# Optimization experiments

Hardware: AMD Instinct MI355X
Metric: run time of the kernel (lower is better)

## Reference

```python
"""Hybrid bidirectional encoder trunk (parallel head groups, Hymba-style) applied to two request groups
with shared weights.

Inputs:
  x_prompt (BATCH, SEQ, D_MODEL), x_sample (DEC_BATCH, DEC_SEQ, D_MODEL)
  meta_tokens (N_META, D_MODEL) prepended to every sequence, dropped from outputs.
Each of DEPTH layers:
  h += 0.5 * SwiGLU1(RMSNorm(h))                                   (macaron half-step)
  u  = RMSNorm(h) @ w_in   -> [q | k | v | conv_B | conv_C | conv_h]
  attention head group: GQA, per-head RMS q/k norm, 2-D axial rotary, bidirectional, 128-query blocks
  conv head group: B * dwconv3_centred(C * h)
  h += concat(per-head RMSNorm(attn), per-group RMSNorm(conv)) @ w_out
  h += 0.5 * SwiGLU2(RMSNorm(h))                                   (macaron half-step)
Final RMSNorm. Outputs: y_prompt (BATCH, SEQ, D_MODEL), y_sample (DEC_BATCH, DEC_SEQ, D_MODEL).
"""
import jax, jax.numpy as jnp
from jax import lax

D_MODEL = 1024
BATCH = 4
SEQ = 4096
DEPTH = 4
DEC_BATCH = 8
DEC_SEQ = 8192

N_META = 16
GRID_W = 64
HEAD_DIM = 64
ATTN_WIDTH = 512
N_Q_HEADS = ATTN_WIDTH // HEAD_DIM
N_KV_HEADS = 2
KV_GROUP = N_Q_HEADS // N_KV_HEADS
KV_WIDTH = N_KV_HEADS * HEAD_DIM
CONV_WIDTH = D_MODEL - ATTN_WIDTH
CONV_GROUPS = CONV_WIDTH // HEAD_DIM
D_FF = 2816
Q_BLOCK = 128
ROPE_THETA = 10000.0
ROPE_PAIRS_AXIS = HEAD_DIM // 4
EPS = 1e-6
IN_WIDTH = ATTN_WIDTH + 2 * KV_WIDTH + 3 * CONV_WIDTH
SPLIT_POINTS = (ATTN_WIDTH,
                ATTN_WIDTH + KV_WIDTH,
                ATTN_WIDTH + 2 * KV_WIDTH,
                ATTN_WIDTH + 2 * KV_WIDTH + CONV_WIDTH,
                ATTN_WIDTH + 2 * KV_WIDTH + 2 * CONV_WIDTH)


def rms_norm(x, g):
    xf = x.astype(jnp.float32)
    y = xf * lax.rsqrt(jnp.mean(xf * xf, axis=-1, keepdims=True) + EPS)
    return (y * g.astype(jnp.float32)).astype(x.dtype)


def group_rms_norm(x, g, n_groups):
    b, l, w = x.shape
    xf = x.astype(jnp.float32).reshape(b, l, n_groups, w // n_groups)
    y = xf * lax.rsqrt(jnp.mean(xf * xf, axis=-1, keepdims=True) + EPS)
    return (y.reshape(b, l, w) * g.astype(jnp.float32)).astype(x.dtype)


def swiglu(x, w_gate, w_up, w_down):
    return (jax.nn.silu(x @ w_gate) * (x @ w_up)) @ w_down


def rope_tables(n_tokens):
    rows = n_tokens // GRID_W
    row = jnp.repeat(jnp.arange(rows, dtype=jnp.float32), GRID_W)
    col = jnp.tile(jnp.arange(GRID_W, dtype=jnp.float32), rows)
    row = jnp.concatenate([jnp.zeros((N_META,), jnp.float32), row])
    col = jnp.concatenate([jnp.zeros((N_META,), jnp.float32), col])
    freqs = ROPE_THETA ** (-jnp.arange(ROPE_PAIRS_AXIS, dtype=jnp.float32) / ROPE_PAIRS_AXIS)
    ang = jnp.concatenate([row[:, None] * freqs, col[:, None] * freqs], axis=-1)
    return jnp.cos(ang), jnp.sin(ang)


def apply_rope(x, cos, sin):
    b, l, h, d = x.shape
    xf = x.astype(jnp.float32).reshape(b, l, h, d // 2, 2)
    x0, x1 = xf[..., 0], xf[..., 1]
    c = cos[None, :, None, :]
    s = sin[None, :, None, :]
    out = jnp.stack([x0 * c - x1 * s, x0 * s + x1 * c], axis=-1)
    return out.reshape(b, l, h, d).astype(x.dtype)


def attend(qb, k, v):
    s = jnp.einsum("bqhgd,bkhd->bhgqk", qb, k, preferred_element_type=jnp.float32)
    p = jax.nn.softmax(s * (HEAD_DIM ** -0.5), axis=-1).astype(v.dtype)
    return jnp.einsum("bhgqk,bkhd->bqhgd", p, v)


def attention_group(a_q, a_k, a_v, q_gain, k_gain, cos, sin):
    b, l, _ = a_q.shape
    q = rms_norm(a_q.reshape(b, l, N_Q_HEADS, HEAD_DIM), q_gain)
    k = rms_norm(a_k.reshape(b, l, N_KV_HEADS, HEAD_DIM), k_gain)
    v = a_v.reshape(b, l, N_KV_HEADS, HEAD_DIM)
    q = apply_rope(q, cos, sin).reshape(b, l, N_KV_HEADS, KV_GROUP, HEAD_DIM)
    k = apply_rope(k, cos, sin)
    o_meta = attend(q[:, :N_META], k, v).reshape(b, N_META, ATTN_WIDTH)
    n = l - N_META
    n_blk = n // Q_BLOCK
    q_blocks = q[:, N_META:].reshape(b, n_blk, Q_BLOCK, N_KV_HEADS, KV_GROUP, HEAD_DIM)
    q_blocks = jnp.moveaxis(q_blocks, 1, 0)
    o = lax.map(lambda qb: attend(qb, k, v), q_blocks)
    o = jnp.moveaxis(o, 0, 1).reshape(b, n, ATTN_WIDTH)
    return jnp.concatenate([o_meta, o], axis=1)


def conv_group(c_b, c_c, c_h, w, bias):
    u = c_c * c_h
    up = jnp.pad(u, ((0, 0), (1, 1), (0, 0)))
    y = up[:, :-2] * w[0] + up[:, 1:-1] * w[1] + up[:, 2:] * w[2] + bias
    return c_b * y


def trunk(x, meta_tokens, ffn1_norm, ffn1_w_gate, ffn1_w_up, ffn1_w_down, mix_norm, w_in,
          q_norm, k_norm, conv_w, conv_b, attn_out_norm, conv_out_norm, w_out,
          ffn2_norm, ffn2_w_gate, ffn2_w_up, ffn2_w_down, final_norm):
    b, n, d = x.shape
    meta = jnp.broadcast_to(meta_tokens[None].astype(x.dtype), (b, N_META, d))
    h = jnp.concatenate([meta, x], axis=1)
    cos, sin = rope_tables(n)
    for l in range(DEPTH):
        h = h + 0.5 * swiglu(rms_norm(h, ffn1_norm[l]), ffn1_w_gate[l], ffn1_w_up[l], ffn1_w_down[l])
        u = rms_norm(h, mix_norm[l]) @ w_in[l]
        a_q, a_k, a_v, c_b, c_c, c_h = jnp.split(u, SPLIT_POINTS, axis=-1)
        y_att = attention_group(a_q, a_k, a_v, q_norm[l], k_norm[l], cos, sin)
        y_conv = conv_group(c_b, c_c, c_h, conv_w[l], conv_b[l])
        y_att = group_rms_norm(y_att, attn_out_norm[l], N_Q_HEADS)
        y_conv = group_rms_norm(y_conv, conv_out_norm[l], CONV_GROUPS)
        h = h + jnp.concatenate([y_att, y_conv], axis=-1) @ w_out[l]
        h = h + 0.5 * swiglu(rms_norm(h, ffn2_norm[l]), ffn2_w_gate[l], ffn2_w_up[l], ffn2_w_down[l])
    return rms_norm(h[:, N_META:], final_norm)


def setup_inputs(seed: int = 0) -> dict:
    key = jax.random.key(seed)
    ks = jax.random.split(key, 24)
    f32 = jnp.float32

    def nrm(k, shape, scale):
        return jax.random.normal(k, shape, f32) * scale

    def gain(k, shape):
        return 1.0 + 0.01 * jax.random.normal(k, shape, f32)

    return {
        "x_prompt": nrm(ks[0], (BATCH, SEQ, D_MODEL), 1.0),
        "x_sample": nrm(ks[1], (DEC_BATCH, DEC_SEQ, D_MODEL), 1.0),
        "meta_tokens": nrm(ks[2], (N_META, D_MODEL), 1.0),
        "ffn1_norm": gain(ks[3], (DEPTH, D_MODEL)),
        "ffn1_w_gate": nrm(ks[4], (DEPTH, D_MODEL, D_FF), D_MODEL ** -0.5),
        "ffn1_w_up": nrm(ks[5], (DEPTH, D_MODEL, D_FF), D_MODEL ** -0.5),
        "ffn1_w_down": nrm(ks[6], (DEPTH, D_FF, D_MODEL), D_FF ** -0.5),
        "mix_norm": gain(ks[7], (DEPTH, D_MODEL)),
        "w_in": nrm(ks[8], (DEPTH, D_MODEL, IN_WIDTH), D_MODEL ** -0.5),
        "q_norm": gain(ks[9], (DEPTH, HEAD_DIM)),
        "k_norm": gain(ks[10], (DEPTH, HEAD_DIM)),
        "conv_w": nrm(ks[11], (DEPTH, 3, CONV_WIDTH), 3 ** -0.5),
        "conv_b": nrm(ks[12], (DEPTH, CONV_WIDTH), 0.01),
        "attn_out_norm": gain(ks[13], (DEPTH, ATTN_WIDTH)),
        "conv_out_norm": gain(ks[14], (DEPTH, CONV_WIDTH)),
        "w_out": nrm(ks[15], (DEPTH, D_MODEL, D_MODEL), D_MODEL ** -0.5),
        "ffn2_norm": gain(ks[16], (DEPTH, D_MODEL)),
        "ffn2_w_gate": nrm(ks[17], (DEPTH, D_MODEL, D_FF), D_MODEL ** -0.5),
        "ffn2_w_up": nrm(ks[18], (DEPTH, D_MODEL, D_FF), D_MODEL ** -0.5),
        "ffn2_w_down": nrm(ks[19], (DEPTH, D_FF, D_MODEL), D_FF ** -0.5),
        "final_norm": gain(ks[20], (D_MODEL,)),
    }


def reference(x_prompt, x_sample, meta_tokens, ffn1_norm, ffn1_w_gate, ffn1_w_up, ffn1_w_down,
              mix_norm, w_in, q_norm, k_norm, conv_w, conv_b, attn_out_norm, conv_out_norm, w_out,
              ffn2_norm, ffn2_w_gate, ffn2_w_up, ffn2_w_down, final_norm):
    y_prompt = trunk(x_prompt, meta_tokens, ffn1_norm, ffn1_w_gate, ffn1_w_up, ffn1_w_down,
                     mix_norm, w_in, q_norm, k_norm, conv_w, conv_b, attn_out_norm, conv_out_norm,
                     w_out, ffn2_norm, ffn2_w_gate, ffn2_w_up, ffn2_w_down, final_norm)
    y_sample = trunk(x_sample, meta_tokens, ffn1_norm, ffn1_w_gate, ffn1_w_up, ffn1_w_down,
                     mix_norm, w_in, q_norm, k_norm, conv_w, conv_b, attn_out_norm, conv_out_norm,
                     w_out, ffn2_norm, ffn2_w_gate, ffn2_w_up, ffn2_w_down, final_norm)
    return (y_prompt, y_sample)
```

## Files before the change

kernel.hip:

```cpp
#include <hip/hip_runtime.h>
#include <hip/hip_cooperative_groups.h>
#include <hip/hip_bf16.h>
#include <cstdio>
#include <cstdint>
#include <cmath>
namespace cg = cooperative_groups;
namespace pg8 {
#define PG8_LAS __attribute__((address_space(3)))
typedef unsigned short bf16_t;
typedef short bf16x8 __attribute__((ext_vector_type(8)));
typedef float f32x4 __attribute__((ext_vector_type(4)));
typedef unsigned u32x4 __attribute__((ext_vector_type(4)));
constexpr int BM = 256, BK = 64, HALF = 128, HTB = HALF * BK * 2  , STAGE_BYTES = 8 * HTB, NXCD = 8, WGM = 8;

__host__ __device__ __forceinline__ int lds_byte(int r, int c) { const int st = (r >> 4) * 2 + (c >> 5), rr = r & 15, cc = c & 31, ob = rr * 64 + cc * 2; return st * 1024 + (ob ^ (((ob >> 9) & 1) << 5)); }
__host__ __device__ __forceinline__ void stage_rc(int b, int& R, int& C) { const int st = b / 1024, sb = b % 1024, swz = sb ^ (((sb >> 9) & 1) << 5); R = (st >> 1) * 16 + swz / 64; C = (st & 1) * 32 + (swz % 64) / 2; }
__host__ __device__ __forceinline__ int perm32(int rho) { const int n = rho >> 4, i = rho & 15; return 8 * (i >> 2) + 4 * n + (i & 3); }

struct Unit { int pm, pn; };
struct Gemm { const bf16_t* A; const bf16_t* Bt; int M, N, K; };

struct StaticOrder {
    int nM, nN, nwg, G, c;
    __host__ __device__ void init(int M, int N, int G_, int c_) { nM = M / BM; nN = N / BM; nwg = nM * nN; G = G_; c = c_; }
    __host__ __device__ bool next(int i, Unit& u) const {
        const long L = (long)i * G + c; if (L >= nwg) return false;
        int wgid = (int)L; { const int q = nwg / NXCD, r = nwg % NXCD, xcd = wgid % NXCD, off = wgid / NXCD; wgid = (xcd < r ? xcd * (q + 1) : r * (q + 1) + (xcd - r) * q) + off; }
        const int nig = WGM * nN, gid = wgid / nig, fm = gid * WGM, gsz = (nM - fm) < WGM ? (nM - fm) : WGM;
        u.pm = fm + ((wgid % nig) % gsz); u.pn = (wgid % nig) / gsz; return true;
    }
    __device__ __forceinline__ void a_ready(const Unit&) const {}
    __device__ __forceinline__ void done(const Unit&) const {}
};

__device__ __forceinline__ unsigned cvt_pk_bf16(float lo, float hi) { unsigned r; asm volatile("v_cvt_pk_bf16_f32 %0, %1, %2" : "=v"(r) : "v"(lo), "v"(hi)); return r; }
constexpr float RMS_EPS = 1e-6f;
__device__ __forceinline__ float row_rstd(const float* stats, int row, int fq) {
    const f32x4 a = *(const f32x4*)(stats + (size_t)row * 16 + 4 * fq);
    float t = (a[0] + a[1]) + (a[2] + a[3]);
    t += __shfl_xor(t, 16); t += __shfl_xor(t, 32);
    return rsqrtf(t * (1.0f / 1024.0f) + RMS_EPS);
}
#define EPI_RS8(rsv) float rsv[8]; _Pragma("unroll") for (int ai_ = 0; ai_ < 2; ++ai_) _Pragma("unroll") for (int m_ = 0; m_ < 4; ++m_) rsv[ai_ * 4 + m_] = row_rstd(stats, row0 + ai_ * HALF + m_ * 16, fq); asm volatile("" ::: "memory")
#define EPI_FENCE() asm volatile("" ::: "memory")
__device__ __forceinline__ float silu_f(float x) { return x * __builtin_amdgcn_rcpf(1.0f + __builtin_amdgcn_exp2f(-1.4426950408889634f * x)); }
__device__ __forceinline__ u32x4 pack8(const f32x4 a, const f32x4 b) { u32x4 w; w.x = cvt_pk_bf16(a[0], a[1]); w.y = cvt_pk_bf16(a[2], a[3]); w.z = cvt_pk_bf16(b[0], b[1]); w.w = cvt_pk_bf16(b[2], b[3]); return w; }

struct EpiGateUp {
    static constexpr bool PERM = true, AFTER_DRAIN = false;
    bf16_t* O; const float* stats; int ldo;
    __device__ __forceinline__ void operator()(const f32x4 (&acc)[2][2][4][2], const Unit& u, int wr, int wc, int fr_in, int fq_in) const {
        int fr = fr_in, fq = fq_in; asm volatile("" : "+v"(fr), "+v"(fq));
        const int row0 = u.pm * BM + wr * 64 + fr, col0 = u.pn * 128 + wc * 32 + 8 * fq;
        EPI_RS8(rsv);
#pragma unroll
        for (int ai = 0; ai < 2; ++ai)
#pragma unroll
            for (int m = 0; m < 4; ++m) { const int row = row0 + ai * HALF + m * 16; const float rs = rsv[ai * 4 + m];
                f32x4 o0, o1;
#pragma unroll
                for (int e = 0; e < 4; ++e) { o0[e] = silu_f(acc[ai][0][m][0][e] * rs) * (acc[ai][1][m][0][e] * rs); o1[e] = silu_f(acc[ai][0][m][1][e] * rs) * (acc[ai][1][m][1][e] * rs); }
                *(u32x4*)(O + (size_t)row * ldo + col0) = pack8(o0, o1); EPI_FENCE(); }
    }
};
struct EpiResid {
    static constexpr bool PERM = true, AFTER_DRAIN = false;
    bf16_t* HB; float* stats; float scale;
    __device__ __forceinline__ void operator()(const f32x4 (&acc)[2][2][4][2], const Unit& u, int wr, int wc, int fr_in, int fq_in) const {
        int fr = fr_in, fq = fq_in; asm volatile("" : "+v"(fr), "+v"(fq));
        const int row0 = u.pm * BM + wr * 64 + fr, col0 = u.pn * BM + wc * 32 + 8 * fq;
#pragma unroll
        for (int ai = 0; ai < 2; ++ai)
#pragma unroll
            for (int m = 0; m < 4; ++m) { const int row = row0 + ai * HALF + m * 16; float ss = 0.f;
#pragma unroll
                for (int bj = 0; bj < 2; ++bj) { u32x4* hp = (u32x4*)(HB + (size_t)row * 1024 + col0 + bj * HALF);
                    const u32x4 w = *hp; f32x4 h0, h1;
                    h0[0] = __uint_as_float(w.x << 16); h0[1] = __uint_as_float(w.x & 0xffff0000u); h0[2] = __uint_as_float(w.y << 16); h0[3] = __uint_as_float(w.y & 0xffff0000u);
                    h1[0] = __uint_as_float(w.z << 16); h1[1] = __uint_as_float(w.z & 0xffff0000u); h1[2] = __uint_as_float(w.w << 16); h1[3] = __uint_as_float(w.w & 0xffff0000u);
                    h0 = h0 + acc[ai][bj][m][0] * scale; h1 = h1 + acc[ai][bj][m][1] * scale;
                    *hp = pack8(h0, h1);
                    ss += ((h0[0] * h0[0] + h0[1] * h0[1]) + (h0[2] * h0[2] + h0[3] * h0[3])) + ((h1[0] * h1[0] + h1[1] * h1[1]) + (h1[2] * h1[2] + h1[3] * h1[3])); }
                ss += __shfl_xor(ss, 16); ss += __shfl_xor(ss, 32);
                if (fq == 0) stats[(size_t)row * 16 + u.pn * 4 + wc] = ss; EPI_FENCE(); }
    }
};
__device__ __forceinline__ int kv_row(int row) {
    if (row < 16384) return row + 64 * (row >> 12);
    if (row < 81920) return row + 64 * (4 + ((row - 16384) >> 13));
    const int q = (row - 81920) >> 6, i = (row - 81920) & 63;
    return (q < 4 ? 4096 * q + 4096 : 16384 + 8192 * (q - 4) + 8192) + 64 * q + i;
}
struct EpiWin {
    static constexpr bool PERM = true, AFTER_DRAIN = false;
    bf16_t *Q, *K, *V, *CB, *U; const float* stats; const float* qg; const float* kg; const float* rope;
    __device__ __forceinline__ void operator()(const f32x4 (&acc)[2][2][4][2], const Unit& u, int wr, int wc, int fr_in, int fq_in) const {
        int fr = fr_in, fq = fq_in; asm volatile("" : "+v"(fr), "+v"(fq));
        const int row0 = u.pm * BM + wr * 64 + fr, pn = u.pn;
        if (pn >= 5) {
            const int col0 = (pn - 5) * 128 + wc * 32 + 8 * fq;
#pragma unroll
            for (int ai = 0; ai < 2; ++ai)
#pragma unroll
                for (int m = 0; m < 4; ++m) { const int row = row0 + ai * HALF + m * 16; const float rs = row_rstd(stats, row, fq), rs2 = rs * rs;
                    const f32x4 o0 = acc[ai][0][m][0] * acc[ai][1][m][0] * rs2, o1 = acc[ai][0][m][1] * acc[ai][1][m][1] * rs2;
                    *(u32x4*)(U + (size_t)row * 512 + col0) = pack8(o0, o1); EPI_FENCE(); }
            return;
        }
        const int hd = 4 * pn + wc;
        const bool is_q = hd < 8, is_k = (hd >= 8 && hd < 10);
        bf16_t* dst; int ldd, cb;
        if (is_q) { dst = Q; ldd = 512; cb = hd * 64; } else if (is_k) { dst = K; ldd = 128; cb = (hd - 8) * 64; }
        else if (hd < 12) { dst = V; ldd = 128; cb = (hd - 10) * 64; } else { dst = CB; ldd = 512; cb = (hd - 12) * 64; }
        cb += 8 * fq;
        if (is_q || is_k) {
            const float* gp = (is_q ? qg : kg) + 8 * fq;
            const float osc = is_q ? (0.125f * 1.4426950408889634f) : 1.0f;
#pragma unroll
            for (int ai = 0; ai < 2; ++ai)
#pragma unroll
                for (int m = 0; m < 4; ++m) { const int row = row0 + ai * HALF + m * 16; const float rs = row_rstd(stats, row, fq);
                    f32x4 v00 = acc[ai][0][m][0] * rs, v01 = acc[ai][0][m][1] * rs, v10 = acc[ai][1][m][0] * rs, v11 = acc[ai][1][m][1] * rs;
                    float ss = ((v00[0] * v00[0] + v00[1] * v00[1]) + (v00[2] * v00[2] + v00[3] * v00[3])) + ((v01[0] * v01[0] + v01[1] * v01[1]) + (v01[2] * v01[2] + v01[3] * v01[3]))
                             + ((v10[0] * v10[0] + v10[1] * v10[1]) + (v10[2] * v10[2] + v10[3] * v10[3])) + ((v11[0] * v11[0] + v11[1] * v11[1]) + (v11[2] * v11[2] + v11[3] * v11[3]));
                    ss += __shfl_xor(ss, 16); ss += __shfl_xor(ss, 32);
                    const float rn = rsqrtf(ss * (1.0f / 64.0f) + RMS_EPS);
                    v00 = v00 * *(const f32x4*)gp * rn; v01 = v01 * *(const f32x4*)(gp + 4) * rn; v10 = v10 * *(const f32x4*)(gp + 32) * rn; v11 = v11 * *(const f32x4*)(gp + 36) * rn;
                    int rp = 0, cp = 0;
                    if (row < 81920) { const int nn = row & (row < 16384 ? 4095 : 8191); rp = nn >> 6; cp = nn & 63; }
                    const float* tr = rope + (size_t)rp * 32 + 8 * fq; const float* tc = rope + (size_t)cp * 32 + 8 * fq;
                    const f32x4 r0 = *(const f32x4*)tr, r1 = *(const f32x4*)(tr + 4), c0 = *(const f32x4*)tc, c1 = *(const f32x4*)(tc + 4);
                    f32x4 o00, o01, o10, o11;
                    o00[0] = v00[0] * r0[0] - v00[1] * r0[1]; o00[1] = v00[0] * r0[1] + v00[1] * r0[0]; o00[2] = v00[2] * r0[2] - v00[3] * r0[3]; o00[3] = v00[2] * r0[3] + v00[3] * r0[2];
                    o01[0] = v01[0] * r1[0] - v01[1] * r1[1]; o01[1] = v01[0] * r1[1] + v01[1] * r1[0]; o01[2] = v01[2] * r1[2] - v01[3] * r1[3]; o01[3] = v01[2] * r1[3] + v01[3] * r1[2];
                    o10[0] = v10[0] * c0[0] - v10[1] * c0[1]; o10[1] = v10[0] * c0[1] + v10[1] * c0[0]; o10[2] = v10[2] * c0[2] - v10[3] * c0[3]; o10[3] = v10[2] * c0[3] + v10[3] * c0[2];
                    o11[0] = v11[0] * c1[0] - v11[1] * c1[1]; o11[1] = v11[0] * c1[1] + v11[1] * c1[0]; o11[2] = v11[2] * c1[2] - v11[3] * c1[3]; o11[3] = v11[2] * c1[3] + v11[3] * c1[2];
                    bf16_t* dp = dst + (size_t)(is_k ? kv_row(row) : row) * ldd + cb;
                    *(u32x4*)dp = pack8(o00 * osc, o01 * osc); *(u32x4*)(dp + 32) = pack8(o10 * osc, o11 * osc); EPI_FENCE(); }
        } else {
#pragma unroll
            for (int ai = 0; ai < 2; ++ai)
#pragma unroll
                for (int m = 0; m < 4; ++m) { const int row = row0 + ai * HALF + m * 16; const float rs = row_rstd(stats, row, fq);
                    bf16_t* dp = dst + (size_t)(hd < 12 ? kv_row(row) : row) * ldd + cb;
// ... 278 lines not shown
    SBAR(); \
    GAPB(o[0]=__builtin_amdgcn_mfma_f32_32x32x16_bf16(PAF(0),VFR(0),o[0],0,0,0), C0,0); \
    GAPB(o[1]=__builtin_amdgcn_mfma_f32_32x32x16_bf16(PAF(0),VFR(4),o[1],0,0,0), C0,4); \
    KRD(GL,0); GAPB(o[0]=__builtin_amdgcn_mfma_f32_32x32x16_bf16(PAF(1),VFR(1),o[0],0,0,0), C0,8); \
    KRD(GL,1); GAPB(o[1]=__builtin_amdgcn_mfma_f32_32x32x16_bf16(PAF(1),VFR(5),o[1],0,0,0), C0,12); \
    KRD(GL,2); GAPB(o[0]=__builtin_amdgcn_mfma_f32_32x32x16_bf16(PAF(2),VFR(2),o[0],0,0,0), C1,0); \
    KRD(GL,3); GAPB(o[1]=__builtin_amdgcn_mfma_f32_32x32x16_bf16(PAF(2),VFR(6),o[1],0,0,0), C1,4); \
    GAPB(o[0]=__builtin_amdgcn_mfma_f32_32x32x16_bf16(PAF(3),VFR(3),o[0],0,0,0), C1,8); \
    GAPB(o[1]=__builtin_amdgcn_mfma_f32_32x32x16_bf16(PAF(3),VFR(7),o[1],0,0,0), C1,12); \
    }while(0)
  int t=1;
  #undef CMASK
  #define CMASK(P0,P1,t) do{}while(0)
  for(;t+5<NT;t+=2){
    STEP(pB0,pB1,pA0,pA1,t,true,true,true);     WAIT_BAR(2); RESC(); ROT();
    STEP(pA0,pA1,pB0,pB1,t+1,true,true,true);   WAIT_BAR(2); RESC(); ROT();
  }
  #undef CMASK
  #define CMASK(P0,P1,t) do{ mmask(P0,P1,(t)>=NT-2,(t)==NT-1); }while(0)
  #define ENDW(tt) do{ if((tt)+3<NT){WAIT_BAR(2);} else if((tt)+2<NT){WAIT_BAR(1);} else {WAIT_BAR(0);} }while(0)
  for(;t+1<NT;t+=2){
    STEP(pB0,pB1,pA0,pA1,t,(t+3<NT),(t+1<NT),(t+1<NT));       ENDW(t);   RESC(); ROT();
    STEP(pA0,pA1,pB0,pB1,t+1,(t+4<NT),(t+2<NT),(t+2<NT));     ENDW(t+1); RESC(); ROT();
  }
  STEP(pB0,pB1,pA0,pA1,NT-1,false,false,false); RESC();
  { float sacc=pB0[0]+pB0[1]; _Pragma("unroll") for(int r=2;r<16;++r)sacc+=pB0[r]; _Pragma("unroll") for(int r=0;r<16;++r)sacc+=pB1[r]; l_reg+=sacc;
    pw0=(u32x4){PKW(pB0,0),PKW(pB0,2),PKW(pB0,4),PKW(pB0,6)};pw1=(u32x4){PKW(pB0,8),PKW(pB0,10),PKW(pB0,12),PKW(pB0,14)};pw2=(u32x4){PKW(pB1,0),PKW(pB1,2),PKW(pB1,4),PKW(pB1,6)};pw3=(u32x4){PKW(pB1,8),PKW(pB1,10),PKW(pB1,12),PKW(pB1,14)};
    SBAR(); pv(o,vb0+sl_cur,PAF(0),PAF(1),PAF(2),PAF(3)); }
  #undef PKW
  #undef PAF
  #undef VFR
  #undef PIN
  #undef MX3
  #undef GAPA
  #undef GAPB
  #undef EX
  #undef VRD
  #undef KRD
  #undef STEP
  #undef ENDW
  {auto rr=__builtin_amdgcn_permlane32_swap(__float_as_uint(l_reg),__float_as_uint(l_reg),false,false);l_reg=__uint_as_float(rr[0])+__uint_as_float(rr[1]);}
  if(hi==0)wsf[32+r32]=l_reg;asm volatile("s_waitcnt lgkmcnt(0)":::"memory");
  float rli[16];
  #pragma unroll
  for(int r=0;r<16;++r)rli[r]=__builtin_amdgcn_rcpf(wsf[32+crow(r,hi)]);
  { bf16*stg=(bf16*)(shm+LDS_OST)+wid*2048;
    #pragma unroll
    for(int r=0;r<16;++r){const int orow=crow(r,hi);
      #pragma unroll
      for(int d0=0;d0<2;++d0)stg[orow*64+d0*32+r32]=__float2bfloat16(o[d0][r]*rli[r]);}
    asm volatile("s_waitcnt lgkmcnt(0)":::"memory");
    #pragma unroll
    for(int i=0;i<4;++i){const int row=i*8+(lane>>3),ch=lane&7; const u32x4 w=*(const u32x4*)(stg+row*64+ch*8);
      float x[8];
      #pragma unroll
      for(int e=0;e<4;++e){x[2*e]=__uint_as_float(w[e]<<16); x[2*e+1]=__uint_as_float(w[e]&0xffff0000u);}
      float ss=((x[0]*x[0]+x[1]*x[1])+(x[2]*x[2]+x[3]*x[3]))+((x[4]*x[4]+x[5]*x[5])+(x[6]*x[6]+x[7]*x[7]));
      ss+=__shfl_xor(ss,1); ss+=__shfl_xor(ss,2); ss+=__shfl_xor(ss,4);
      const float rn=rsqrtf(ss*(1.0f/64.0f)+1e-6f);
      u32x4 v; v.x=cvtpk_s(x[0]*rn,x[1]*rn); v.y=cvtpk_s(x[2]*rn,x[3]*rn); v.z=cvtpk_s(x[4]*rn,x[5]*rn); v.w=cvtpk_s(x[6]*rn,x[7]*rn);
      const long orow_g=is_meta?(metarow+(row&15)):(qrow0+wid*QBLK+row);
      const int h_o=is_meta?(h+2*wid+(row>>4)):h;
      const bool ok=(!is_meta)||(wid<2);
      if(ok) ATTN_STORE16(O+orow_g*OP+h_o*D+ch*8,v);} }
  asm volatile("s_waitcnt lgkmcnt(0)\n\ts_barrier":::"memory");
  #undef DMA_K
  #undef TROW
  #undef DMA_V
  #undef CMASK
  #undef START
  #undef RESC
  #undef ROT
}
constexpr int ATTN_LDS_BYTES=LDS_BYTES;
#undef SBAR
#undef WAIT_BAR
}

constexpr int NWAVES = 8;
constexpr int DM = 1024, DFF = 2816, NIN = 2304, DEPTH = 4;
constexpr int NREAL = 81920, MB = 81920, MP = 82688;
constexpr int NSEQ = 12;
constexpr size_t MiB = 1u << 20;
constexpr size_t WS_CTL = 0, WS_ROPE = 4096, WS_STATS = 32768, WS_W = 6 * MiB, WS_H = 165 * MiB, WS_BIG = 327 * MiB;
constexpr size_t WS_END = WS_BIG + (size_t)MP * 2816 * 2;
constexpr size_t W_GU = (size_t)2 * DFF * DM, W_D = (size_t)DM * DFF, W_IN = (size_t)NIN * DM, W_OUT = (size_t)DM * DM;
constexpr size_t WL_1GU = 0, WL_1D = WL_1GU + W_GU, WL_IN = WL_1D + W_D, WL_OUT = WL_IN + W_IN, WL_2GU = WL_OUT + W_OUT, WL_2D = WL_2GU + W_GU, WL_SZ = WL_2D + W_D;
static_assert(WS_STATS + (size_t)MP * 16 * 4 <= WS_W && WS_W + WL_SZ * 2 * DEPTH <= WS_H && WS_H + (size_t)MP * DM * 2 <= WS_BIG, "ws map");
constexpr int RING_BYTES = 131072, LDS_BYTES = 147456;
static_assert(attn_body::ATTN_LDS_BYTES <= RING_BYTES, "attention LDS");

#define LAS __attribute__((address_space(3)))
typedef unsigned short bf16;
typedef unsigned v4u __attribute__((ext_vector_type(4)));
typedef float f32x4 __attribute__((ext_vector_type(4)));
__device__ __forceinline__ unsigned f2bf(float f) { unsigned u = __builtin_bit_cast(unsigned, f); return (u + 0x7fffu + ((u >> 16) & 1u)) >> 16; }
__device__ __forceinline__ unsigned pk2(float lo, float hi) { return f2bf(lo) | (f2bf(hi) << 16); }
__device__ __forceinline__ float bflo(unsigned w) { return __builtin_bit_cast(float, w << 16); }
__device__ __forceinline__ float bfhi(unsigned w) { return __builtin_bit_cast(float, w & 0xffff0000u); }
__device__ __forceinline__ float wave_sum(float v) {
#pragma unroll
    for (int o = 1; o < 64; o <<= 1) v += __shfl_xor(v, o);
    return v;
}
__device__ __forceinline__ void tr_item(const float* W, int K, int N, const float* gain, bf16* WT, int drow0, LAS float* scr, int k0, int n0, int lane) {
#pragma unroll 8
    for (int i = 0; i < 32; ++i) { const int kk = 2 * i + (lane >> 5); const float g = gain ? gain[k0 + kk] : 1.0f; scr[kk * 33 + (lane & 31)] = g * W[(size_t)(k0 + kk) * N + n0 + (lane & 31)]; }
    asm volatile("s_waitcnt lgkmcnt(0)" ::: "memory");
    const int c = lane & 7;
#pragma unroll
    for (int j = 0; j < 4; ++j) { const int n = (lane >> 3) + 8 * j; const LAS float* s = scr + (8 * c) * 33 + n;
        v4u o; o.x = pk2(s[0 * 33], s[1 * 33]); o.y = pk2(s[2 * 33], s[3 * 33]); o.z = pk2(s[4 * 33], s[5 * 33]); o.w = pk2(s[6 * 33], s[7 * 33]);
        *(v4u*)(WT + (size_t)(drow0 + n) * K + k0 + 8 * c) = o; }
    asm volatile("s_waitcnt lgkmcnt(0)" ::: "memory");
}
__device__ __forceinline__ int win_drow(int n0) {
    if (n0 < 1280) { const int hd = n0 >> 6, bj = (n0 >> 5) & 1; return 256 * (hd >> 2) + 128 * bj + 32 * (hd & 3); }
    if (n0 < 1792) { const int t = (n0 - 1280) >> 7, w = (n0 - 1280) & 127; return 1280 + 256 * t + w; }
    { const int t = (n0 - 1792) >> 7, w = (n0 - 1792) & 127; return 1280 + 256 * t + 128 + w; }
}
__device__ __forceinline__ long seq_base(int q) { return q < 4 ? 4096L * q : 16384L + 8192L * (q - 4); }

struct Args { const float* in[21]; float* out; unsigned char* ws; };

__global__ void __launch_bounds__(NWAVES * 64, 2) hymba_fwd(Args args) {
    extern __shared__ __attribute__((aligned(16))) unsigned char lds[];
    cg::grid_group grid = cg::this_grid();
    const int tid = threadIdx.x, lane0 = tid & 63, wave = __builtin_amdgcn_readfirstlane(tid >> 6);
    const int G = gridDim.x, bx = blockIdx.x;
    const int gw = bx * NWAVES + wave, NGW = G * NWAVES;
    unsigned char* ws = args.ws;
    unsigned* ctl = (unsigned*)(ws + WS_CTL);
    float* rope = (float*)(ws + WS_ROPE);
    float* stats = (float*)(ws + WS_STATS);
    bf16* Wb = (bf16*)(ws + WS_W);
    bf16* HB = (bf16*)(ws + WS_H);
    bf16* BIG = (bf16*)(ws + WS_BIG);
    bf16* ACT = BIG;
    bf16* Qb = BIG; bf16* Kb = BIG + (size_t)MP * 512; bf16* Vb = BIG + (size_t)MP * 640; bf16* CBb = BIG + (size_t)MP * 768; bf16* Ub = BIG + (size_t)MP * 1280; bf16* Yb = BIG + (size_t)MP * 1792;
    LAS unsigned char* ldsp = (LAS unsigned char*)lds;
    const float* x_prompt = args.in[0]; const float* x_sample = args.in[1]; const float* meta = args.in[2];

    {
        const int lane = lane0;
        if (bx == 0 && tid < 64) ctl[tid] = 0u;
        { const int gt = bx * (NWAVES * 64) + tid;
          if (gt < 2048) { const int pos = gt >> 4, i = gt & 15; const double fr = exp2(-(double)i * (13.287712379549449 / 16.0)); double s, c; sincos((double)pos * fr, &s, &c); rope[2 * gt] = (float)c; rope[2 * gt + 1] = (float)s; } }
        LAS float* scr = (LAS float*)(ldsp + wave * 16384);
        constexpr int I_GU = 16 * 88, I_D = 44 * 32, I_IN = 16 * 72, I_OUT = 16 * 32, I_L = 4 * I_GU + 2 * I_D + I_IN + I_OUT;
        for (int it = gw; it < DEPTH * I_L; it += NGW) {
            const int l = it / I_L; int r = it % I_L; bf16* WL = Wb + (size_t)l * WL_SZ;
            if (r < 4 * I_GU) { const int which = r / I_GU; r %= I_GU; const int kb = r / 88, nb = r % 88, n0 = 32 * nb;
                const float* W = args.in[(which < 2 ? 4 : 17) + (which & 1)] + (size_t)l * DM * DFF; const float* gn = args.in[which < 2 ? 3 : 16] + l * DM;
                tr_item(W, DM, DFF, gn, WL + (which < 2 ? WL_1GU : WL_2GU), 256 * (n0 >> 7) + (n0 & 127) + ((which & 1) ? 128 : 0), scr, 64 * kb, n0, lane); continue; }
            r -= 4 * I_GU;
            if (r < 2 * I_D) { const int which = r / I_D; r %= I_D; const int kb = r / 32, nb = r % 32;
                tr_item(args.in[which ? 19 : 6] + (size_t)l * DFF * DM, DFF, DM, nullptr, WL + (which ? WL_2D : WL_1D), 32 * nb, scr, 64 * kb, 32 * nb, lane); continue; }
            r -= 2 * I_D;
            if (r < I_IN) { const int kb = r / 72, nb = r % 72;
                tr_item(args.in[8] + (size_t)l * DM * NIN, DM, NIN, args.in[7] + l * DM, WL + WL_IN, win_drow(32 * nb), scr, 64 * kb, 32 * nb, lane); continue; }
            r -= I_IN;
            { const int kb = r / 32, nb = r % 32; const int k0 = 64 * kb;
              const float* gn = (k0 < 512) ? (args.in[13] + l * 512 + 0) : (args.in[14] + l * 512 - 512);
              tr_item(args.in[15] + (size_t)l * DM * DM, DM, DM, gn, WL + WL_OUT, 32 * nb, scr, k0, 32 * nb, lane); }
        }
        for (int row = gw; row < MP; row += NGW) {
            const float* src = nullptr;
            if (row < 16384) src = x_prompt + (size_t)row * DM; else if (row < NREAL) src = x_sample + (size_t)(row - 16384) * DM;
            else { const int i = (row - MB) & 63; if (i < 16) src = meta + (size_t)i * DM; }
            f32x4 v[4]; float ss = 0.f;
#pragma unroll
            for (int j = 0; j < 4; ++j) { v[j] = src ? ((const f32x4*)src)[lane + 64 * j] : (f32x4){0.f, 0.f, 0.f, 0.f}; ss += (v[j][0] * v[j][0] + v[j][1] * v[j][1]) + (v[j][2] * v[j][2] + v[j][3] * v[j][3]); }
            ss = wave_sum(ss);
#pragma unroll
            for (int j = 0; j < 4; ++j) {
                ((unsigned long long*)(HB + (size_t)row * DM))[lane + 64 * j] = (unsigned long long)pk2(v[j][0], v[j][1]) | ((unsigned long long)pk2(v[j][2], v[j][3]) << 32); }
            if (lane < 16) stats[(size_t)row * 16 + lane] = (lane == 0) ? ss : 0.f;
        }
    }
    grid.sync();

    for (int l = 0; l < DEPTH; ++l) {
        const bf16* WL = Wb + (size_t)l * WL_SZ;
        for (int s = 0; s < 2; ++s) {
            if (s == 1) {
#ifndef NO_WIN
                { pg8::Gemm g{HB, WL + WL_IN, MP, NIN, DM}; pg8::StaticOrder S; S.init(MP, NIN, G, bx);
                  pg8::EpiWin E{Qb, Kb, Vb, CBb, Ub, stats, args.in[9] + l * 64, args.in[10] + l * 64, rope};
                  pg8::gemm_phase<pg8::EpiWin, pg8::StaticOrder, true, true>(ldsp, g, S, E); }
#endif

                grid.sync();
                {
                    int lane = lane0; asm volatile("" : "+v"(lane));
                    const float* cw = args.in[11] + (size_t)l * 3 * 512; const float* cbias = args.in[12] + (size_t)l * 512;
                    LAS volatile unsigned* qslot = (LAS volatile unsigned*)(ldsp + RING_BYTES);
                    constexpr int UPG_S = 4 * 32 + 1, UPG_P = 4 * 16 + 1, NU_S = 8 * 2 * UPG_S, NU_P = 4 * 2 * UPG_P, NU = NU_S + NU_P, NCH = MP / 64;
                    for (;;) {
                        if (tid == 0) qslot[0] = atomicAdd(ctl + l, 1u);
                        __syncthreads();
                        const int idx = __builtin_amdgcn_readfirstlane((int)qslot[0]);
                        if (idx >= NU + NCH) break;
                        if (idx < NU) {
                            int q, rem, nqb;
                            if (idx < NU_S) { q = 4 + idx / (2 * UPG_S); rem = idx % (2 * UPG_S); nqb = 32; } else { const int i2 = idx - NU_S; q = i2 / (2 * UPG_P); rem = i2 % (2 * UPG_P); nqb = 16; }
                            const int upg = 4 * nqb + 1, kvg = rem / upg, r2 = rem % upg;
                            const int is_meta = (r2 == 4 * nqb) ? 1 : 0, h = is_meta ? 4 * kvg : 4 * kvg + r2 / nqb, b = is_meta ? 0 : r2 % nqb;
                            const long sb = seq_base(q);
#ifndef NO_ATT
                            attn_body::attn_unit<8>(sb + 256L * b, is_meta, sb + 64L * q, nqb * 4, (long)(MB + 64 * q), h,
                                (const attn_body::bf16*)Qb, (const attn_body::bf16*)Kb, (const attn_body::bf16*)Vb, (attn_body::bf16*)Yb, (char*)lds);
#endif
                        } else {
                            f32x4 w0[2], w1[2], w2[2], bb[2];
#pragma unroll
                            for (int j = 0; j < 2; ++j) { w0[j] = *(const f32x4*)(cw + 8 * lane + 4 * j); w1[j] = *(const f32x4*)(cw + 512 + 8 * lane + 4 * j); w2[j] = *(const f32x4*)(cw + 1024 + 8 * lane + 4 * j); bb[j] = *(const f32x4*)(cbias + 8 * lane + 4 * j); }
                            const int rbase = (idx - NU) * 64 + wave * 8;
                            for (int rr = 0; rr < 8; ++rr) {
                                const int row = rbase + rr;
                                long prev = -1, next = -1; bool valid = true;
                                if (row < NREAL) { const int q = row < 16384 ? (row >> 12) : 4 + ((row - 16384) >> 13); const int nlen = row < 16384 ? 4096 : 8192; const int n = row & (nlen - 1);
                                    prev = (n == 0) ? (long)(MB + 64 * q + 15) : (long)row - 1; next = (n == nlen - 1) ? -1L : (long)row + 1; }
                                else { const int q = (row - MB) >> 6, i = (row - MB) & 63; valid = i < 16; prev = (i == 0) ? -1L : (long)row - 1; next = (i == 15) ? seq_base(q) : (long)row + 1; }
                                v4u* yo = (v4u*)(Yb + (size_t)row * 1024 + 512) + lane;
                                if (!valid) { *yo = (v4u){0u, 0u, 0u, 0u}; *((v4u*)(Yb + (size_t)row * 1024) + lane) = (v4u){0u, 0u, 0u, 0u}; continue; }
                                const v4u uc = *((const v4u*)(Ub + (size_t)row * 512) + lane);
                                const v4u up = prev >= 0 ? *((const v4u*)(Ub + (size_t)prev * 512) + lane) : (v4u){0u, 0u, 0u, 0u};
                                const v4u un = next >= 0 ? *((const v4u*)(Ub + (size_t)next * 512) + lane) : (v4u){0u, 0u, 0u, 0u};
                                const v4u cbv = *((const v4u*)(CBb + (size_t)row * 512) + lane);
                                float y[8]; float ss = 0.f;
#pragma unroll
                                for (int e = 0; e < 8; ++e) { const int wi = e >> 1; const bool hi_ = e & 1;
                                    const float a = hi_ ? bfhi(up[wi]) : bflo(up[wi]), b = hi_ ? bfhi(uc[wi]) : bflo(uc[wi]), c = hi_ ? bfhi(un[wi]) : bflo(un[wi]), d = hi_ ? bfhi(cbv[wi]) : bflo(cbv[wi]);
                                    const float t = a * w0[e >> 2][e & 3] + b * w1[e >> 2][e & 3] + c * w2[e >> 2][e & 3] + bb[e >> 2][e & 3];
                                    y[e] = d * t; ss += y[e] * y[e]; }
                                ss += __shfl_xor(ss, 1); ss += __shfl_xor(ss, 2); ss += __shfl_xor(ss, 4);
                                const float rn = rsqrtf(ss * (1.0f / 64.0f) + 1e-6f);
                                v4u o; o.x = pk2(y[0] * rn, y[1] * rn); o.y = pk2(y[2] * rn, y[3] * rn); o.z = pk2(y[4] * rn, y[5] * rn); o.w = pk2(y[6] * rn, y[7] * rn);
                                *yo = o;
                            }
                            __syncthreads();
                        }
                    }
                }
                grid.sync();
#ifndef NO_WOUT
                { const int Mr = (l == DEPTH - 1) ? NREAL : MP; pg8::Gemm g{Yb, WL + WL_OUT, Mr, DM, DM}; pg8::StaticOrder S; S.init(Mr, DM, G, bx);
                  pg8::EpiResid E{HB, stats, 1.0f};
                  pg8::gemm_phase<pg8::EpiResid, pg8::StaticOrder, true, true>(ldsp, g, S, E); }
#endif

                grid.sync();
            }
#ifndef NO_GU
            { const int Mr = (l == DEPTH - 1 && s == 1) ? NREAL : MP; pg8::Gemm g{HB, WL + (s ? WL_2GU : WL_1GU), Mr, 2 * DFF, DM}; pg8::StaticOrder S; S.init(Mr, 2 * DFF, G, bx);
              pg8::EpiGateUp E{ACT, stats, DFF};
              pg8::gemm_phase<pg8::EpiGateUp, pg8::StaticOrder, true, true>(ldsp, g, S, E); }
#endif

            grid.sync();
#ifndef NO_DOWN
            { const int Mr = (l == DEPTH - 1 && s == 1) ? NREAL : MP; pg8::Gemm g{ACT, WL + (s ? WL_2D : WL_1D), Mr, DM, DFF}; pg8::StaticOrder S; S.init(Mr, DM, G, bx);
              pg8::EpiResid E{HB, stats, 0.5f};
              pg8::gemm_phase<pg8::EpiResid, pg8::StaticOrder, true, true>(ldsp, g, S, E); }
#endif

            grid.sync();
        }
    }
    {
        int lane = lane0; asm volatile("" : "+v"(lane));
        const float* fn = args.in[20]; f32x4 gnv[4];
#pragma unroll
        for (int j = 0; j < 4; ++j) gnv[j] = ((const f32x4*)fn)[lane + 64 * j];
        for (int row = gw; row < NREAL; row += NGW) {
            f32x4 v[4]; float ss = 0.f;
#pragma unroll
            for (int j = 0; j < 4; ++j) { const unsigned long long w = ((const unsigned long long*)(HB + (size_t)row * DM))[lane + 64 * j]; const unsigned lo = (unsigned)w, hi = (unsigned)(w >> 32);
                v[j][0] = bflo(lo); v[j][1] = bfhi(lo); v[j][2] = bflo(hi); v[j][3] = bfhi(hi); ss += (v[j][0] * v[j][0] + v[j][1] * v[j][1]) + (v[j][2] * v[j][2] + v[j][3] * v[j][3]); }
            const float rs = rsqrtf(wave_sum(ss) * (1.0f / 1024.0f) + 1e-6f);
#pragma unroll
            for (int j = 0; j < 4; ++j) ((f32x4*)(args.out + (size_t)row * DM))[lane + 64 * j] = v[j] * rs * gnv[j];
        }
    }
}

extern "C" void kernel_launch(void* const* d_in, const int* in_sizes, int n_in, void* d_out, int out_size, void* d_ws, size_t ws_size, hipStream_t stream) {
    static int grid = 0;
    if (grid == 0) {
        if (n_in != 21 || out_size != NREAL * DM || ws_size < WS_END || in_sizes[8] != DEPTH * DM * NIN) {
            fprintf(stderr, "kernel_launch: unexpected shapes: n_in %d out %d ws %zu (need %zu) w_in %d\n", n_in, out_size, ws_size, (size_t)WS_END, n_in > 8 ? in_sizes[8] : -1); grid = -1; return; }
        int dev = 0, cus = 0, per_cu = 0;
        (void)hipGetDevice(&dev); (void)hipDeviceGetAttribute(&cus, hipDeviceAttributeMultiprocessorCount, dev);
        if (hipFuncSetAttribute((const void*)hymba_fwd, hipFuncAttributeMaxDynamicSharedMemorySize, LDS_BYTES) != hipSuccess) { fprintf(stderr, "kernel_launch: hipFuncSetAttribute failed\n"); grid = -1; return; }
        (void)hipOccupancyMaxActiveBlocksPerMultiprocessor(&per_cu, (const void*)hymba_fwd, NWAVES * 64, LDS_BYTES);
        if (per_cu < 1) { fprintf(stderr, "kernel_launch: occupancy query says %d blocks per CU\n", per_cu); per_cu = 1; }
        (void)hipGetLastError();
        grid = cus;
    }
    if (grid < 0) return;
    Args a{};
    for (int i = 0; i < 21; ++i) a.in[i] = (const float*)d_in[i];
    a.out = (float*)d_out; a.ws = (unsigned char*)d_ws;
    void* kargs[] = {&a};
    hipError_t e = hipLaunchCooperativeKernel((const void*)hymba_fwd, dim3(grid), dim3(NWAVES * 64), kargs, LDS_BYTES, stream);
    if (e != hipSuccess) fprintf(stderr, "cooperative launch failed: %s (grid %d)\n", hipGetErrorString(e), grid);
}
```

Measured before the change: 19.23 ms.

## Replace grid.sync with hierarchical XCD barrier, restructure SwiGLU epilogue and row loops

Replaces the cooperative-groups grid.sync calls between phases with a custom two-level barrier. Blocks first arrive on a per-XCD counter, then one leader per XCD joins a top-level counter, and the barrier has spin timeouts. The SwiGLU epilogue is rewritten to apply rs once (via rs^2 on gate·up) and batch the exp/rcp calls. The input-staging and final-norm row loops now process two rows per iteration for memory-level parallelism, and a transpose loop unroll factor is raised. The custom barrier adds risk from hand-written memory fences and a timeout path that could silently break ordering; the control region is also enlarged.

```diff
diff --git a/kernel.hip b/kernel.hip
--- a/kernel.hip
+++ b/kernel.hip
@@ -56,10 +56,15 @@
 #pragma unroll
         for (int ai = 0; ai < 2; ++ai)
 #pragma unroll
-            for (int m = 0; m < 4; ++m) { const int row = row0 + ai * HALF + m * 16; const float rs = rsv[ai * 4 + m];
+            for (int m = 0; m < 4; ++m) { const int row = row0 + ai * HALF + m * 16; const float rs = rsv[ai * 4 + m], c1 = -1.4426950408889634f * rs, rs2 = rs * rs;
+                float t[8], gu[8];
+#pragma unroll
+                for (int e = 0; e < 8; ++e) { const float g = acc[ai][0][m][e >> 2][e & 3]; t[e] = __builtin_amdgcn_exp2f(g * c1); gu[e] = g * acc[ai][1][m][e >> 2][e & 3]; }
+#pragma unroll
+                for (int e = 0; e < 8; ++e) t[e] = __builtin_amdgcn_rcpf(1.0f + t[e]);
                 f32x4 o0, o1;
 #pragma unroll
-                for (int e = 0; e < 4; ++e) { o0[e] = silu_f(acc[ai][0][m][0][e] * rs) * (acc[ai][1][m][0][e] * rs); o1[e] = silu_f(acc[ai][0][m][1][e] * rs) * (acc[ai][1][m][1][e] * rs); }
+                for (int e = 0; e < 4; ++e) { o0[e] = gu[e] * (t[e] * rs2); o1[e] = gu[4 + e] * (t[4 + e] * rs2); }
                 *(u32x4*)(O + (size_t)row * ldo + col0) = pack8(o0, o1); EPI_FENCE(); }
     }
 };
@@ -504,11 +509,12 @@
 constexpr int NREAL = 81920, MB = 81920, MP = 82688;
 constexpr int NSEQ = 12;
 constexpr size_t MiB = 1u << 20;
-constexpr size_t WS_CTL = 0, WS_ROPE = 4096, WS_STATS = 32768, WS_W = 6 * MiB, WS_H = 165 * MiB, WS_BIG = 327 * MiB;
+constexpr size_t WS_CTL = 0, WS_ROPE = 65536, WS_STATS = 131072, WS_W = 6 * MiB, WS_H = 165 * MiB, WS_BIG = 327 * MiB;
 constexpr size_t WS_END = WS_BIG + (size_t)MP * 2816 * 2;
 constexpr size_t W_GU = (size_t)2 * DFF * DM, W_D = (size_t)DM * DFF, W_IN = (size_t)NIN * DM, W_OUT = (size_t)DM * DM;
 constexpr size_t WL_1GU = 0, WL_1D = WL_1GU + W_GU, WL_IN = WL_1D + W_D, WL_OUT = WL_IN + W_IN, WL_2GU = WL_OUT + W_OUT, WL_2D = WL_2GU + W_GU, WL_SZ = WL_2D + W_D;
 static_assert(WS_STATS + (size_t)MP * 16 * 4 <= WS_W && WS_W + WL_SZ * 2 * DEPTH <= WS_H && WS_H + (size_t)MP * DM * 2 <= WS_BIG, "ws map");
+constexpr int CTL_WORDS = 16384, CW_BAR = 4096;
 constexpr int RING_BYTES = 131072, LDS_BYTES = 147456;
 static_assert(attn_body::ATTN_LDS_BYTES <= RING_BYTES, "attention LDS");
 
@@ -526,7 +532,7 @@
     return v;
 }
 __device__ __forceinline__ void tr_item(const float* W, int K, int N, const float* gain, bf16* WT, int drow0, LAS float* scr, int k0, int n0, int lane) {
-#pragma unroll 8
+#pragma unroll 16
     for (int i = 0; i < 32; ++i) { const int kk = 2 * i + (lane >> 5); const float g = gain ? gain[k0 + kk] : 1.0f; scr[kk * 33 + (lane & 31)] = g * W[(size_t)(k0 + kk) * N + n0 + (lane & 31)]; }
     asm volatile("s_waitcnt lgkmcnt(0)" ::: "memory");
     const int c = lane & 7;
@@ -542,6 +548,77 @@
     { const int t = (n0 - 1792) >> 7, w = (n0 - 1792) & 127; return 1280 + 256 * t + 128 + w; }
 }
 __device__ __forceinline__ long seq_base(int q) { return q < 4 ? 4096L * q : 16384L + 8192L * (q - 4); }
+
+#define GAS __attribute__((address_space(1)))
+#define XB_TMO      128
+#define XB_XCNT(j)  (256  + 64 * (j))
+#define XB_XSUB(j)  (1280 + 64 * (j))
+#define XB_XGEN(j)  (2304 + 64 * (j))
+#define XB_TOP      3328
+#define XB_TOPGEN   3392
+#define XCD_BAR_WORDS 3456
+#define XB_SPIN_CAP (1u << 18)
+
+__device__ __forceinline__ unsigned xb_ld(unsigned* p)              { return __hip_atomic_load(p, __ATOMIC_RELAXED, __HIP_MEMORY_SCOPE_AGENT); }
+__device__ __forceinline__ unsigned xb_add(unsigned* p, unsigned v) { return __hip_atomic_fetch_add(p, v, __ATOMIC_RELAXED, __HIP_MEMORY_SCOPE_AGENT); }
+__device__ __forceinline__ unsigned xb_xcc_id() { return (unsigned)__builtin_amdgcn_s_getreg((3 << 11) | 20) & 0xFu; }
+#define XB_SPIN(cond, bar) do { unsigned _sp = 0; while (cond) { __builtin_amdgcn_s_sleep(1); \
+    if ((++_sp & 255u) == 0u) { if (xb_ld(&(bar)[XB_TMO])) break; if (_sp > XB_SPIN_CAP) { atomicAdd(&(bar)[XB_TMO], 1u); break; } } } } while (0)
+
+struct XcdBarrier {
+    unsigned* bar; unsigned x;
+    volatile LAS unsigned* st;
+};
+
+__device__ __forceinline__ XcdBarrier xcd_barrier_post(unsigned* bar, volatile LAS unsigned* st) {
+    XcdBarrier b; b.bar = bar; b.x = xb_xcc_id(); b.st = st;
+    if (threadIdx.x == 0) (void)xb_add(&bar[XB_XCNT(b.x)], 1u);
+    return b;
+}
+__device__ __forceinline__ void xcd_barrier_complete(unsigned* bar, unsigned x, unsigned& nloc, unsigned& nx) {
+    const unsigned G = gridDim.x * gridDim.y * gridDim.z;
+    unsigned sum, cnt, mine, sp = 0u;
+    for (;;) {
+        sum = 0u; cnt = 0u; mine = 0u;
+#pragma unroll
+        for (unsigned j = 0; j < 16; ++j) { const unsigned c = xb_ld(&bar[XB_XCNT(j)]); sum += c; cnt += (c > 0u) ? 1u : 0u; mine = (j == x) ? c : mine; }
+        if (sum == G) break;
+        __builtin_amdgcn_s_sleep(1);
+        if ((++sp & 255u) == 0u) { if (xb_ld(&bar[XB_TMO])) break; if (sp > XB_SPIN_CAP) { atomicAdd(&bar[XB_TMO], 1u); break; } }
+    }
+    nloc = mine > 0u ? mine : 1u; nx = cnt > 0u ? cnt : 1u;
+}
+
+__device__ __forceinline__ void xcd_barrier(const XcdBarrier& b) {
+    asm volatile("s_waitcnt vmcnt(0)" ::: "memory");
+    __syncthreads();
+    if (threadIdx.x == 0) {
+        unsigned* bar = b.bar;
+        __builtin_amdgcn_s_waitcnt(0);
+        unsigned nloc = b.st[0], nx = b.st[1];
+        if (nloc == 0u) { xcd_barrier_complete(bar, b.x, nloc, nx); b.st[0] = nloc; b.st[1] = nx; }
+        const unsigned old = xb_add(&bar[XB_XSUB(b.x)], 1u);
+        const unsigned gen = old / nloc;
+        if (old + 1u == (gen + 1u) * nloc) {
+            __builtin_amdgcn_fence(__ATOMIC_RELEASE, "agent");
+            asm volatile("s_waitcnt vmcnt(0)" ::: "memory");
+            const unsigned og = xb_add(&bar[XB_TOP], 1u);
+            const unsigned tg = og / nx;
+            if (og + 1u == (tg + 1u) * nx) xb_add(&bar[XB_TOPGEN], 1u);
+            else XB_SPIN(xb_ld(&bar[XB_TOPGEN]) == tg, bar);
+            __builtin_amdgcn_fence(__ATOMIC_ACQUIRE, "agent");
+            xb_add(&bar[XB_XGEN(b.x)], 1u);
+            asm volatile("s_waitcnt vmcnt(0)" ::: "memory");
+        } else {
+            XB_SPIN(xb_ld(&bar[XB_XGEN(b.x)]) == gen, bar);
+            __builtin_amdgcn_fence(__ATOMIC_ACQUIRE, "agent");
+            asm volatile("s_waitcnt vmcnt(0)" ::: "memory");
+        }
+    }
+    __syncthreads();
+}
+
+static_assert(CW_BAR + XCD_BAR_WORDS <= CTL_WORDS && CTL_WORDS * 4 <= (int)WS_ROPE, "ctl map");
 
 struct Args { const float* in[21]; float* out; unsigned char* ws; };
 
@@ -565,7 +642,8 @@
 
     {
         const int lane = lane0;
-        if (bx == 0 && tid < 64) ctl[tid] = 0u;
+        for (int i = bx * (NWAVES * 64) + tid; i < CTL_WORDS; i += G * NWAVES * 64) ctl[i] = 0u;
+        if (tid < 2) ((LAS unsigned*)(ldsp + RING_BYTES + 128))[tid] = 0u;
         { const int gt = bx * (NWAVES * 64) + tid;
           if (gt < 2048) { const int pos = gt >> 4, i = gt & 15; const double fr = exp2(-(double)i * (13.287712379549449 / 16.0)); double s, c; sincos((double)pos * fr, &s, &c); rope[2 * gt] = (float)c; rope[2 * gt + 1] = (float)s; } }
         LAS float* scr = (LAS float*)(ldsp + wave * 16384);
@@ -586,21 +664,29 @@
               const float* gn = (k0 < 512) ? (args.in[13] + l * 512 + 0) : (args.in[14] + l * 512 - 512);
               tr_item(args.in[15] + (size_t)l * DM * DM, DM, DM, gn, WL + WL_OUT, 32 * nb, scr, k0, 32 * nb, lane); }
         }
-        for (int row = gw; row < MP; row += NGW) {
-            const float* src = nullptr;
-            if (row < 16384) src = x_prompt + (size_t)row * DM; else if (row < NREAL) src = x_sample + (size_t)(row - 16384) * DM;
-            else { const int i = (row - MB) & 63; if (i < 16) src = meta + (size_t)i * DM; }
-            f32x4 v[4]; float ss = 0.f;
-#pragma unroll
-            for (int j = 0; j < 4; ++j) { v[j] = src ? ((const f32x4*)src)[lane + 64 * j] : (f32x4){0.f, 0.f, 0.f, 0.f}; ss += (v[j][0] * v[j][0] + v[j][1] * v[j][1]) + (v[j][2] * v[j][2] + v[j][3] * v[j][3]); }
-            ss = wave_sum(ss);
-#pragma unroll
-            for (int j = 0; j < 4; ++j) {
-                ((unsigned long long*)(HB + (size_t)row * DM))[lane + 64 * j] = (unsigned long long)pk2(v[j][0], v[j][1]) | ((unsigned long long)pk2(v[j][2], v[j][3]) << 32); }
-            if (lane < 16) stats[(size_t)row * 16 + lane] = (lane == 0) ? ss : 0.f;
+        for (int row0 = gw; row0 < MP; row0 += 2 * NGW) {
+            f32x4 v[2][4]; float ss[2]; const int rows[2] = {row0, row0 + NGW};
+#pragma unroll
+            for (int r = 0; r < 2; ++r) { const int row = rows[r]; const float* src = nullptr;
+                if (row < 16384) src = x_prompt + (size_t)row * DM; else if (row < NREAL) src = x_sample + (size_t)(row - 16384) * DM;
+                else if (row < MP) { const int i = (row - MB) & 63; if (i < 16) src = meta + (size_t)i * DM; }
+#pragma unroll
+                for (int j = 0; j < 4; ++j) v[r][j] = src ? ((const f32x4*)src)[lane + 64 * j] : (f32x4){0.f, 0.f, 0.f, 0.f}; }
+#pragma unroll
+            for (int r = 0; r < 2; ++r) { float s = 0.f;
+#pragma unroll
+                for (int j = 0; j < 4; ++j) s += (v[r][j][0] * v[r][j][0] + v[r][j][1] * v[r][j][1]) + (v[r][j][2] * v[r][j][2] + v[r][j][3] * v[r][j][3]);
+                ss[r] = wave_sum(s); }
+#pragma unroll
+            for (int r = 0; r < 2; ++r) { const int row = rows[r]; if (row < MP) {
+#pragma unroll
+                for (int j = 0; j < 4; ++j)
+                    ((unsigned long long*)(HB + (size_t)row * DM))[lane + 64 * j] = (unsigned long long)pk2(v[r][j][0], v[r][j][1]) | ((unsigned long long)pk2(v[r][j][2], v[r][j][3]) << 32);
+                if (lane < 16) stats[(size_t)row * 16 + lane] = (lane == 0) ? ss[r] : 0.f; } }
         }
     }
     grid.sync();
+    const XcdBarrier xbar = xcd_barrier_post(ctl + CW_BAR, (volatile LAS unsigned*)(ldsp + RING_BYTES + 128));
 
     for (int l = 0; l < DEPTH; ++l) {
         const bf16* WL = Wb + (size_t)l * WL_SZ;
@@ -612,7 +698,7 @@
                   pg8::gemm_phase<pg8::EpiWin, pg8::StaticOrder, true, true>(ldsp, g, S, E); }
 #endif
 
-                grid.sync();
+                xcd_barrier(xbar);
                 {
                     int lane = lane0; asm volatile("" : "+v"(lane));
                     const float* cw = args.in[11] + (size_t)l * 3 * 512; const float* cbias = args.in[12] + (size_t)l * 512;
@@ -665,14 +751,14 @@
                         }
                     }
                 }
-                grid.sync();
+                xcd_barrier(xbar);
 #ifndef NO_WOUT
                 { const int Mr = (l == DEPTH - 1) ? NREAL : MP; pg8::Gemm g{Yb, WL + WL_OUT, Mr, DM, DM}; pg8::StaticOrder S; S.init(Mr, DM, G, bx);
                   pg8::EpiResid E{HB, stats, 1.0f};
                   pg8::gemm_phase<pg8::EpiResid, pg8::StaticOrder, true, true>(ldsp, g, S, E); }
 #endif
 
-                grid.sync();
+                xcd_barrier(xbar);
             }
 #ifndef NO_GU
             { const int Mr = (l == DEPTH - 1 && s == 1) ? NREAL : MP; pg8::Gemm g{HB, WL + (s ? WL_2GU : WL_1GU), Mr, 2 * DFF, DM}; pg8::StaticOrder S; S.init(Mr, 2 * DFF, G, bx);
@@ -680,14 +766,14 @@
               pg8::gemm_phase<pg8::EpiGateUp, pg8::StaticOrder, true, true>(ldsp, g, S, E); }
 #endif
 
-            grid.sync();
+            xcd_barrier(xbar);
 #ifndef NO_DOWN
             { const int Mr = (l == DEPTH - 1 && s == 1) ? NREAL : MP; pg8::Gemm g{ACT, WL + (s ? WL_2D : WL_1D), Mr, DM, DFF}; pg8::StaticOrder S; S.init(Mr, DM, G, bx);
               pg8::EpiResid E{HB, stats, 0.5f};
               pg8::gemm_phase<pg8::EpiResid, pg8::StaticOrder, true, true>(ldsp, g, S, E); }
 #endif
 
-            grid.sync();
+            xcd_barrier(xbar);
         }
     }
     {
@@ -695,14 +781,21 @@
         const float* fn = args.in[20]; f32x4 gnv[4];
 #pragma unroll
         for (int j = 0; j < 4; ++j) gnv[j] = ((const f32x4*)fn)[lane + 64 * j];
-        for (int row = gw; row < NREAL; row += NGW) {
-            f32x4 v[4]; float ss = 0.f;
-#pragma unroll
-            for (int j = 0; j < 4; ++j) { const unsigned long long w = ((const unsigned long long*)(HB + (size_t)row * DM))[lane + 64 * j]; const unsigned lo = (unsigned)w, hi = (unsigned)(w >> 32);
-                v[j][0] = bflo(lo); v[j][1] = bfhi(lo); v[j][2] = bflo(hi); v[j][3] = bfhi(hi); ss += (v[j][0] * v[j][0] + v[j][1] * v[j][1]) + (v[j][2] * v[j][2] + v[j][3] * v[j][3]); }
-            const float rs = rsqrtf(wave_sum(ss) * (1.0f / 1024.0f) + 1e-6f);
-#pragma unroll
-            for (int j = 0; j < 4; ++j) ((f32x4*)(args.out + (size_t)row * DM))[lane + 64 * j] = v[j] * rs * gnv[j];
+        for (int row0 = gw; row0 < NREAL; row0 += 2 * NGW) {
+            unsigned long long w[2][4];
+#pragma unroll
+            for (int r = 0; r < 2; ++r) { const int row = row0 + r * NGW < NREAL ? row0 + r * NGW : row0;
+#pragma unroll
+                for (int j = 0; j < 4; ++j) w[r][j] = ((const unsigned long long*)(HB + (size_t)row * DM))[lane + 64 * j]; }
+#pragma unroll
+            for (int r = 0; r < 2; ++r) { const int row = row0 + r * NGW; f32x4 v[4]; float ss = 0.f;
+#pragma unroll
+                for (int j = 0; j < 4; ++j) { const unsigned lo = (unsigned)w[r][j], hi = (unsigned)(w[r][j] >> 32);
+                    v[j][0] = bflo(lo); v[j][1] = bfhi(lo); v[j][2] = bflo(hi); v[j][3] = bfhi(hi); ss += (v[j][0] * v[j][0] + v[j][1] * v[j][1]) + (v[j][2] * v[j][2] + v[j][3] * v[j][3]); }
+                const float rs = rsqrtf(wave_sum(ss) * (1.0f / 1024.0f) + 1e-6f);
+                if (row < NREAL) {
+#pragma unroll
+                    for (int j = 0; j < 4; ++j) ((f32x4*)(args.out + (size_t)row * DM))[lane + 64 * j] = v[j] * rs * gnv[j]; } }
         }
     }
 }
```

After: 18.95 ms. No clear change (-1.4%).
